# Optimization experiments

Hardware: AMD Instinct MI355X
Metric: run time of the kernel (lower is better)

The kernel has to match this reference:

```python
"""One inference step of a hybrid decoder trunk (DEPTH layers) for a prompt group and a sample group sharing weights.

Per layer (parallel gated branches, Griffin/Hawk-style merge):
  h = rmsnorm(x)
  [u_pool | q | k | v | g_a | g_b] = h @ w_in            (one combined input projection)
  A = multi-scale causal pooling mixer on u_pool (4 channel groups, trailing windows 2/4/8/16)
  B = sliding-window GQA (window 128, QK-norm, NoPE, per-head attention sinks) on q, k, v
  x = x + w_out( sigmoid(g_a) * (A @ w_pool_proj) + sigmoid(g_b) * (B @ w_attn_proj) )
  x = x + SwiGLU(rmsnorm(x))

Inputs:
  x_prompt   (BATCH, SEQ, D_MODEL)        positions 0..SEQ-1
  x_sample   (DEC_BATCH, DEC_SEQ, D_MODEL) positions PAST_LEN..PAST_LEN+DEC_SEQ-1
  cache_k, cache_v (DEPTH, DEC_BATCH, W_BUF, N_KV_HEADS, HEAD_DIM): QK-normed keys / values of the
             last W_BUF = min(WINDOW, PAST_LEN) positions (contiguous window buffer, oldest first)
  state_pool (DEPTH, DEC_BATCH, POOL_BUF, POOL_WIDTH): last POOL_BUF pooling-branch input rows
  weights with a leading DEPTH axis.
Returns (y_prompt, y_sample, new_k_prompt, new_v_prompt, new_pool_prompt,
         new_k_sample, new_v_sample, new_pool_sample):
  y_prompt (BATCH, SEQ, D_MODEL); y_sample (DEC_BATCH, DEC_SEQ, D_MODEL)
  new_k_prompt, new_v_prompt (DEPTH, BATCH, W_BUF, N_KV_HEADS, HEAD_DIM)
  new_pool_prompt (DEPTH, BATCH, POOL_BUF, POOL_WIDTH)
  new_k_sample, new_v_sample (DEPTH, DEC_BATCH, W_BUF, N_KV_HEADS, HEAD_DIM)
  new_pool_sample (DEPTH, DEC_BATCH, POOL_BUF, POOL_WIDTH)
"""
import jax, jax.numpy as jnp
from jax import lax
import numpy as np

D_MODEL = 1024
BATCH = 8
SEQ = 2048
DEPTH = 1
DEC_BATCH = 128
DEC_SEQ = 1
PAST_LEN = 8192

POOL_WINDOWS = (2, 4, 8, 16)
POOL_GROUPS = len(POOL_WINDOWS)
POOL_GROUP_WIDTH = 128
POOL_WIDTH = POOL_GROUPS * POOL_GROUP_WIDTH
POOL_BUF = max(POOL_WINDOWS) - 1
N_HEADS = 8
N_KV_HEADS = 2
HEAD_DIM = 64
GROUP = N_HEADS // N_KV_HEADS
Q_WIDTH = N_HEADS * HEAD_DIM
KV_WIDTH = N_KV_HEADS * HEAD_DIM
WINDOW = 128
BLOCK = WINDOW
D_FF = ((8 * D_MODEL + 3 * 256 - 1) // (3 * 256)) * 256
IN_WIDTH = POOL_WIDTH + Q_WIDTH + 2 * KV_WIDTH + 2 * D_MODEL
EPS = 1e-6
NEG = -1e30


def rms_norm(x, g):
    xf = x.astype(jnp.float32)
    y = xf * lax.rsqrt(jnp.mean(xf * xf, axis=-1, keepdims=True) + EPS)
    return (y * g.astype(jnp.float32)).astype(x.dtype)


def split_in(h, w_in, q_norm, k_norm):
    z = h @ w_in
    idx = np.cumsum([POOL_WIDTH, Q_WIDTH, KV_WIDTH, KV_WIDTH, D_MODEL]).tolist()
    u, q, k, v, ga, gb = jnp.split(z, idx, axis=-1)
    lead = z.shape[:-1]
    q = rms_norm(q.reshape(*lead, N_HEADS, HEAD_DIM), q_norm)
    k = rms_norm(k.reshape(*lead, N_KV_HEADS, HEAD_DIM), k_norm)
    v = v.reshape(*lead, N_KV_HEADS, HEAD_DIM)
    return u, q, k, v, ga, gb


def pool_mix(u_ext, pos, mix_w, scale):
    """u_ext: (N, POOL_BUF + T, POOL_WIDTH), the POOL_BUF preceding rows then the T new rows.
    pos: (T,) absolute positions of the new rows. Trailing mean over min(w, pos+1) rows minus the token."""
    n, _, c = u_ext.shape
    t = pos.shape[0]
    uf = u_ext.astype(jnp.float32)
    cs = jnp.concatenate([jnp.zeros((n, 1, c), jnp.float32), jnp.cumsum(uf, axis=1)], axis=1)
    end = cs[:, POOL_BUF + 1:]
    u_new = uf[:, POOL_BUF:]
    outs = []
    for g, w in enumerate(POOL_WINDOWS):
        sl = slice(g * POOL_GROUP_WIDTH, (g + 1) * POOL_GROUP_WIDTH)
        start = cs[:, POOL_BUF + 1 - w: POOL_BUF + 1 - w + t, sl]
        cnt = jnp.minimum(pos + 1, w).astype(jnp.float32)[None, :, None]
        outs.append((end[..., sl] - start) / cnt - u_new[..., sl])
    y = jnp.stack(outs, axis=2).astype(u_ext.dtype)
    y = jnp.einsum("ntgc,gcd->ntgd", y, mix_w).reshape(n, t, POOL_WIDTH)
    return y * scale


def sink_attention(q, k, v, mask, sinks):
    """q: (N, Tq, N_HEADS, D); k, v: (N, Tk, N_KV_HEADS, D); mask broadcastable to (N, KVH, G, Tq, Tk)."""
    n, tq = q.shape[:2]
    qg = q.reshape(n, tq, N_KV_HEADS, GROUP, HEAD_DIM)
    s = jnp.einsum("nqkgd,nskd->nkgqs", qg, k).astype(jnp.float32) * (HEAD_DIM ** -0.5)
    s = jnp.where(mask, s, NEG)
    sink = sinks.astype(jnp.float32).reshape(N_KV_HEADS, GROUP)[None, :, :, None, None]
    m = jnp.maximum(jnp.max(s, axis=-1, keepdims=True), sink)
    p = jnp.exp(s - m)
    denom = jnp.sum(p, axis=-1, keepdims=True) + jnp.exp(sink - m)
    o = jnp.einsum("nkgqs,nskd->nqkgd", (p / denom).astype(v.dtype), v)
    return o.reshape(n, tq, Q_WIDTH)


def merge_branches(y_pool, y_attn, ga, gb, w_pool_proj, w_attn_proj, w_out):
    merged = jax.nn.sigmoid(ga) * (y_pool @ w_pool_proj) + jax.nn.sigmoid(gb) * (y_attn @ w_attn_proj)
    return merged @ w_out


def swiglu(h, w_gate, w_up, w_down):
    return (jax.nn.silu(h @ w_gate) * (h @ w_up)) @ w_down


def prompt_layer(x, w_buf, norm1, w_in, q_norm, k_norm, sinks, pool_mix_w, pool_scale,
                 w_pool_proj, w_attn_proj, w_out, norm2, w_gate, w_up, w_down):
    b, s, _ = x.shape
    h = rms_norm(x, norm1)
    u, q, k, v, ga, gb = split_in(h, w_in, q_norm, k_norm)
    pos = jnp.arange(s)
    u_ext = jnp.concatenate([jnp.zeros((b, POOL_BUF, POOL_WIDTH), u.dtype), u], axis=1)
    y_pool = pool_mix(u_ext, pos, pool_mix_w, pool_scale)
    nb = s // BLOCK
    qb = q.reshape(b * nb, BLOCK, N_HEADS, HEAD_DIM)

    def band(a):
        ab = a.reshape(b, nb, BLOCK, N_KV_HEADS, HEAD_DIM)
        prev = jnp.concatenate([jnp.zeros_like(ab[:, :1]), ab[:, :-1]], axis=1)
        return jnp.concatenate([prev, ab], axis=2).reshape(b * nb, 2 * BLOCK, N_KV_HEADS, HEAD_DIM)

    kk, vv = band(k), band(v)
    blk = jnp.arange(nb)[:, None]
    qpos = blk * BLOCK + jnp.arange(BLOCK)[None, :]
    kpos = (blk - 1) * BLOCK + jnp.arange(2 * BLOCK)[None, :]
    d = qpos[:, :, None] - kpos[:, None, :]
    mask = (kpos[:, None, :] >= 0) & (d >= 0) & (d <= WINDOW)
    mask = jnp.broadcast_to(mask[None], (b, nb, BLOCK, 2 * BLOCK)).reshape(b * nb, 1, 1, BLOCK, 2 * BLOCK)
    y_attn = sink_attention(qb, kk, vv, mask, sinks).reshape(b, s, Q_WIDTH)
    x = x + merge_branches(y_pool, y_attn, ga, gb, w_pool_proj, w_attn_proj, w_out)
    x = x + swiglu(rms_norm(x, norm2), w_gate, w_up, w_down)
    return x, k[:, s - w_buf:], v[:, s - w_buf:], u[:, s - POOL_BUF:]


def sample_layer(x, cache_k, cache_v, state_pool, norm1, w_in, q_norm, k_norm, sinks, pool_mix_w,
                 pool_scale, w_pool_proj, w_attn_proj, w_out, norm2, w_gate, w_up, w_down):
    _, t, _ = x.shape
    w_buf = cache_k.shape[1]
    h = rms_norm(x, norm1)
    u, q, k, v, ga, gb = split_in(h, w_in, q_norm, k_norm)
    pos = PAST_LEN + jnp.arange(t)
    u_ext = jnp.concatenate([state_pool, u], axis=1)
    y_pool = pool_mix(u_ext, pos, pool_mix_w, pool_scale)
    kk = jnp.concatenate([cache_k, k], axis=1)
    vv = jnp.concatenate([cache_v, v], axis=1)
    kpos = jnp.concatenate([PAST_LEN - w_buf + jnp.arange(w_buf), pos])
    d = pos[:, None] - kpos[None, :]
    mask = ((d >= 0) & (d <= WINDOW))[None, None, None]
    y_attn = sink_attention(q, kk, vv, mask, sinks)
    x = x + merge_branches(y_pool, y_attn, ga, gb, w_pool_proj, w_attn_proj, w_out)
    x = x + swiglu(rms_norm(x, norm2), w_gate, w_up, w_down)
    return x, kk[:, -w_buf:], vv[:, -w_buf:], u_ext[:, -POOL_BUF:]


def setup_inputs(seed: int = 0) -> dict:
    key = jax.random.key(seed)
    ks = jax.random.split(key, 20)
    w_buf = min(WINDOW, PAST_LEN)
    f32 = jnp.float32

    def nrm(k, shape, scale):
        return jax.random.normal(k, shape, f32) * scale

    return {
        "x_prompt": nrm(ks[0], (BATCH, SEQ, D_MODEL), 1.0),
        "x_sample": nrm(ks[1], (DEC_BATCH, DEC_SEQ, D_MODEL), 1.0),
        "cache_k": nrm(ks[2], (DEPTH, DEC_BATCH, w_buf, N_KV_HEADS, HEAD_DIM), 1.0),
        "cache_v": nrm(ks[3], (DEPTH, DEC_BATCH, w_buf, N_KV_HEADS, HEAD_DIM), 1.0),
        "state_pool": nrm(ks[4], (DEPTH, DEC_BATCH, POOL_BUF, POOL_WIDTH), 1.0),
        "norm1": 1.0 + nrm(ks[5], (DEPTH, D_MODEL), 0.05),
        "w_in": nrm(ks[6], (DEPTH, D_MODEL, IN_WIDTH), D_MODEL ** -0.5),
        "q_norm": 1.0 + nrm(ks[7], (DEPTH, HEAD_DIM), 0.05),
        "k_norm": 1.0 + nrm(ks[8], (DEPTH, HEAD_DIM), 0.05),
        "sinks": nrm(ks[9], (DEPTH, N_HEADS), 0.5),
        "pool_mix_w": nrm(ks[10], (DEPTH, POOL_GROUPS, POOL_GROUP_WIDTH, POOL_GROUP_WIDTH), POOL_GROUP_WIDTH ** -0.5),
        "pool_scale": 1.0 + nrm(ks[11], (DEPTH, POOL_WIDTH), 0.1),
        "w_pool_proj": nrm(ks[12], (DEPTH, POOL_WIDTH, D_MODEL), POOL_WIDTH ** -0.5),
        "w_attn_proj": nrm(ks[13], (DEPTH, Q_WIDTH, D_MODEL), Q_WIDTH ** -0.5),
        "w_out": nrm(ks[14], (DEPTH, D_MODEL, D_MODEL), D_MODEL ** -0.5),
        "norm2": 1.0 + nrm(ks[15], (DEPTH, D_MODEL), 0.05),
        "w_gate": nrm(ks[16], (DEPTH, D_MODEL, D_FF), D_MODEL ** -0.5),
        "w_up": nrm(ks[17], (DEPTH, D_MODEL, D_FF), D_MODEL ** -0.5),
        "w_down": nrm(ks[18], (DEPTH, D_FF, D_MODEL), D_FF ** -0.5),
    }


def reference(x_prompt, x_sample, cache_k, cache_v, state_pool, norm1, w_in, q_norm, k_norm, sinks,
              pool_mix_w, pool_scale, w_pool_proj, w_attn_proj, w_out, norm2, w_gate, w_up, w_down):
    w_buf = cache_k.shape[2]
    xp, xs = x_prompt, x_sample
    kp, vp, pp, ksn, vsn, psn = [], [], [], [], [], []
    for l in range(DEPTH):
        shared = (norm1[l], w_in[l], q_norm[l], k_norm[l], sinks[l], pool_mix_w[l], pool_scale[l],
                  w_pool_proj[l], w_attn_proj[l], w_out[l], norm2[l], w_gate[l], w_up[l], w_down[l])
        xp, k_l, v_l, p_l = prompt_layer(xp, w_buf, *shared)
        xs, ks_l, vs_l, ps_l = sample_layer(xs, cache_k[l], cache_v[l], state_pool[l], *shared)
        kp.append(k_l); vp.append(v_l); pp.append(p_l)
        ksn.append(ks_l); vsn.append(vs_l); psn.append(ps_l)
    return (xp, xs, jnp.stack(kp), jnp.stack(vp), jnp.stack(pp), jnp.stack(ksn), jnp.stack(vsn), jnp.stack(psn))
```

## Files before the change

kernel.hip:

```cpp
#include <hip/hip_runtime.h>
#include <hip/hip_cooperative_groups.h>
#include <cstdio>
#include <cstdint>
namespace cg = cooperative_groups;

#define LAS __attribute__((address_space(3)))
typedef unsigned short bf16_t;
typedef short bf16x8 __attribute__((ext_vector_type(8)));
typedef short s16x4 __attribute__((ext_vector_type(4)));
typedef float f32x4 __attribute__((ext_vector_type(4)));
typedef float f32x16 __attribute__((ext_vector_type(16)));
typedef unsigned u32x4 __attribute__((ext_vector_type(4)));
typedef unsigned u32x2 __attribute__((ext_vector_type(2)));

constexpr int D = 1024, SEQ = 2048, NB = 8, MP = NB * SEQ, NS = 128, MV = MP + NS, MPAD = 16640;
constexpr int INW = 3328, FF = 2816, PW = 512;
constexpr int ZC_Q = 512, ZC_K = 1024, ZC_V = 1152, ZC_GA = 1280, ZC_GB = 2304;
constexpr float EPS = 1e-6f;
constexpr float LOG2E = 1.4426950408889634f;
constexpr float C2 = 0.125f * LOG2E;
constexpr size_t O_Y = 0, O_KP = 16908288, O_VP = 17039360, O_PP = 17170432, O_KS = 17231872, O_VS = 19329024, O_PS = 21426176;
constexpr size_t MiB = 1u << 20;
constexpr size_t WS_SUMSQ = 0;
constexpr size_t WS_BAR = 1 * MiB, WS_BAR_BYTES = 16384;
// ... 114 lines not shown
        for (int a = 0; a < 2; ++a)
#pragma unroll
            for (int b = 0; b < 2; ++b)
#pragma unroll
                for (int m = 0; m < 4; ++m)
#pragma unroll
                    for (int n = 0; n < 2; ++n) acc[a][b][m][n] = (f32x4){0.f, 0.f, 0.f, 0.f};
        cur = nxt; cA = nA; cB = nB; ++ui;
        if (wr == 1) PG8_BAR;
    }
    PG8_WAIT_V(0);
    PG8_BAR;
#undef PG8_SA
#undef PG8_SB
#undef PG8_STAGE
#undef PG8_LDA
#undef PG8_LDB
#undef PG8_MMA
#undef PG8_WAIT_V
#undef PG8_WAIT_L
#undef PG8_BAR
#undef PG8_SCHED
}

typedef f32x4 Acc[2][2][4][2];
__device__ __forceinline__ u32x4 pack8(const f32x4 v0, const f32x4 v1) { u32x4 w; w.x = cvt_pk_bf16(v0[0], v0[1]); w.y = cvt_pk_bf16(v0[2], v0[3]); w.z = cvt_pk_bf16(v1[0], v1[1]); w.w = cvt_pk_bf16(v1[2], v1[3]); return w; }

struct EpiZ {
    static constexpr bool HAS_MID = false;
    bf16_t* Z;
    __device__ __forceinline__ void operator()(Acc& acc, const Unit& u, int wr, int wc, int fr, int fq) const {
        int row0 = u.pm * BM + wr * 64 + fr; asm volatile("" : "+v"(row0)); const int col0 = u.pn * BM + wc * 32 + 8 * fq; const bool sig = u.pn >= 5;
#pragma unroll
        for (int ai = 0; ai < 2; ++ai)
#pragma unroll
            for (int m = 0; m < 4; ++m) { bf16_t* rowp = Z + (size_t)(row0 + ai * HALF + m * 16) * INW + col0;
#pragma unroll
                for (int bj = 0; bj < 2; ++bj) { f32x4 v0 = acc[ai][bj][m][0], v1 = acc[ai][bj][m][1];
                    if (sig) {
#pragma unroll
                        for (int e = 0; e < 4; ++e) { v0[e] = fsigmoid(v0[e]); v1[e] = fsigmoid(v1[e]); } }
                    *(u32x4*)(rowp + bj * HALF) = pack8(v0, v1); } }
    }
};
struct EpiBf {
    static constexpr bool HAS_MID = false;
    bf16_t* O; int ldc;
    __device__ __forceinline__ void operator()(Acc& acc, const Unit& u, int wr, int wc, int fr, int fq) const {
        int row0 = u.pm * BM + wr * 64 + fr; asm volatile("" : "+v"(row0)); const int col0 = u.pn * BM + wc * 32 + 8 * fq;
#pragma unroll
        for (int ai = 0; ai < 2; ++ai)
#pragma unroll
            for (int m = 0; m < 4; ++m) { bf16_t* rowp = O + (size_t)(row0 + ai * HALF + m * 16) * ldc + col0;
#pragma unroll
                for (int bj = 0; bj < 2; ++bj) *(u32x4*)(rowp + bj * HALF) = pack8(acc[ai][bj][m][0], acc[ai][bj][m][1]); }
    }
};
struct EpiMerge {
    static constexpr bool HAS_MID = true;
    const bf16_t* Z; bf16_t* O;
    __device__ __forceinline__ void mid(Acc& acc, const Unit& u, int wr, int wc, int fr, int fq) const {
        int row0 = u.pm * BM + wr * 64 + fr; asm volatile("" : "+v"(row0)); const int col0 = u.pn * BM + wc * 32 + 8 * fq;
#pragma unroll
        for (int ai = 0; ai < 2; ++ai)
#pragma unroll
            for (int m = 0; m < 4; ++m) { const bf16_t* zr = Z + (size_t)(row0 + ai * HALF + m * 16) * INW + col0;
#pragma unroll
                for (int bj = 0; bj < 2; ++bj) { const u32x4 a = *(const u32x4*)(zr + ZC_GA + bj * HALF), b = *(const u32x4*)(zr + ZC_GB + bj * HALF);
#pragma unroll
                    for (int e = 0; e < 4; ++e) { const float r0 = bflo(a[e]) * __builtin_amdgcn_rcpf(bflo(b[e])), r1 = bfhi(a[e]) * __builtin_amdgcn_rcpf(bfhi(b[e]));
                        acc[ai][bj][m][e >> 1][(e & 1) * 2] *= r0; acc[ai][bj][m][e >> 1][(e & 1) * 2 + 1] *= r1; } }
                asm volatile("" ::: "memory"); }
    }
    __device__ __forceinline__ void operator()(Acc& acc, const Unit& u, int wr, int wc, int fr, int fq) const {
        int row0 = u.pm * BM + wr * 64 + fr; asm volatile("" : "+v"(row0)); const int col0 = u.pn * BM + wc * 32 + 8 * fq;
#pragma unroll
        for (int ai = 0; ai < 2; ++ai)
#pragma unroll
            for (int m = 0; m < 4; ++m) { const size_t row = (size_t)(row0 + ai * HALF + m * 16); const bf16_t* zr = Z + row * INW + col0; bf16_t* rowp = O + row * D + col0;
#pragma unroll
                for (int bj = 0; bj < 2; ++bj) { const u32x4 b = *(const u32x4*)(zr + ZC_GB + bj * HALF); f32x4 v0 = acc[ai][bj][m][0], v1 = acc[ai][bj][m][1];
                    v0[0] *= bflo(b[0]); v0[1] *= bfhi(b[0]); v0[2] *= bflo(b[1]); v0[3] *= bfhi(b[1]); v1[0] *= bflo(b[2]); v1[1] *= bfhi(b[2]); v1[2] *= bflo(b[3]); v1[3] *= bfhi(b[3]);
                    *(u32x4*)(rowp + bj * HALF) = pack8(v0, v1); } }
    }
};
struct EpiX1 {
    static constexpr bool HAS_MID = false;
    const float* xp; const float* xs; float* out; bf16_t* X1B; float* sumsq;
    __device__ __forceinline__ void operator()(Acc& acc, const Unit& u, int wr, int wc, int fr, int fq) const {
        if (!u.last) return;
        int row0 = u.pm * BM + wr * 64 + fr; asm volatile("" : "+v"(row0)); const int col0 = u.pn * BM + wc * 32 + 8 * fq;
#pragma unroll
        for (int ai = 0; ai < 2; ++ai)
#pragma unroll
            for (int m = 0; m < 4; ++m) { const int row = row0 + ai * HALF + m * 16; const bool valid = row < MV;
                const float* xr = (row < MP ? xp + (size_t)row * D : xs + (size_t)(valid ? row - MP : 0) * D) + col0;
                float ss = 0.f;
#pragma unroll
                for (int bj = 0; bj < 2; ++bj) { f32x4 v0 = acc[ai][bj][m][0], v1 = acc[ai][bj][m][1];
                    if (valid) { v0 += *(const f32x4*)(xr + bj * HALF); v1 += *(const f32x4*)(xr + bj * HALF + 4);
                        *(f32x4*)(out + (size_t)row * D + col0 + bj * HALF) = v0; *(f32x4*)(out + (size_t)row * D + col0 + bj * HALF + 4) = v1; }
                    ss += (v0[0] * v0[0] + v0[1] * v0[1]) + (v0[2] * v0[2] + v0[3] * v0[3]) + (v1[0] * v1[0] + v1[1] * v1[1]) + (v1[2] * v1[2] + v1[3] * v1[3]);
                    *(u32x4*)(X1B + (size_t)row * D + col0 + bj * HALF) = pack8(v0, v1); }
                ss += __shfl_xor(ss, 16); ss += __shfl_xor(ss, 32);
                if (fq == 0) atomicAdd(sumsq + row, ss); }
    }
};
struct EpiAct {
    static constexpr bool HAS_MID = false;
    const float* sumsq; bf16_t* ACT;
    __device__ __forceinline__ void operator()(Acc& acc, const Unit& u, int wr, int wc, int fr, int fq) const {
        int row0 = u.pm * BM + wr * 64 + fr; asm volatile("" : "+v"(row0)); const int col0 = u.pn * HALF + wc * 32 + 8 * fq;
#pragma unroll
        for (int ai = 0; ai < 2; ++ai)
#pragma unroll
            for (int m = 0; m < 4; ++m) { const int row = row0 + ai * HALF + m * 16; const float rstd = __builtin_amdgcn_rsqf(sumsq[row] * (1.0f / D) + EPS);
                f32x4 o[2];
#pragma unroll
                for (int n = 0; n < 2; ++n)
#pragma unroll
                    for (int e = 0; e < 4; ++e) { const float gt = acc[ai][0][m][n][e] * rstd, up = acc[ai][1][m][n][e] * rstd; o[n][e] = gt * up * fsigmoid(gt); }
                *(u32x4*)(ACT + (size_t)row * FF + col0) = pack8(o[0], o[1]); }
    }
};
struct EpiY {
    static constexpr bool HAS_MID = false;
    float* out;
    __device__ __forceinline__ void operator()(Acc& acc, const Unit& u, int wr, int wc, int fr, int fq) const {
        if (!u.last) return;
        int row0 = u.pm * BM + wr * 64 + fr; asm volatile("" : "+v"(row0)); const int col0 = u.pn * BM + wc * 32 + 8 * fq;
#pragma unroll
        for (int ai = 0; ai < 2; ++ai)
#pragma unroll
            for (int m = 0; m < 4; ++m) { const int row = row0 + ai * HALF + m * 16;
                if (row < MV) { float* orow = out + (size_t)row * D + col0;
#pragma unroll
                    for (int bj = 0; bj < 2; ++bj) { const f32x4 a = *(const f32x4*)(orow + bj * HALF), b = *(const f32x4*)(orow + bj * HALF + 4);
                        *(f32x4*)(orow + bj * HALF) = a + acc[ai][bj][m][0]; *(f32x4*)(orow + bj * HALF + 4) = b + acc[ai][bj][m][1]; } } }
    }
};
}

struct SrcPlain { const float* W; int N; __device__ __forceinline__ float operator()(int k, int n) const { return W[(size_t)k * N + n]; } };
struct SrcMix { const float* mix; const float* scale;
    __device__ __forceinline__ float operator()(int k, int n) const { return mix[((size_t)(n >> 7) * 128 + k) * 128 + (n & 127)] * scale[n]; } };
struct SrcCat { const float* wp; const float* wa;
    __device__ __forceinline__ float operator()(int k, int n) const { return k < 512 ? wp[(size_t)k * D + n] : wa[(size_t)(k - 512) * D + n]; } };
struct SrcGU { const float* wg; const float* wu; const float* nrm;
    __device__ __forceinline__ float operator()(int k, int n) const { const int t = n >> 8, j = n & 255, col = 128 * t + (j & 127); const float* w = (const float*)((uintptr_t)wg + (uintptr_t)(j >> 7) * ((uintptr_t)wu - (uintptr_t)wg)); return w[(size_t)k * FF + col] * nrm[k]; } };

template <class Src>
__device__ __forceinline__ void transpose_item(const Src src, bf16_t* WT, int ldk, int nblk, int item, LAS float* scr, int lane) {
    const int kb = item / nblk, nb = item % nblk, k0 = 64 * kb, n0 = 32 * nb;
#pragma unroll 8
    for (int i = 0; i < 32; ++i) { const int kk = 2 * i + (lane >> 5); scr[kk * 33 + (lane & 31)] = src(k0 + kk, n0 + (lane & 31)); }
    LDS_WAIT();
    const int c = lane & 7;
#pragma unroll
    for (int j = 0; j < 4; ++j) { const int n = (lane >> 3) + 8 * j; const LAS float* s = scr + (8 * c) * 33 + n;
        u32x4 o; o.x = cvt_pk_bf16(s[0 * 33], s[1 * 33]); o.y = cvt_pk_bf16(s[2 * 33], s[3 * 33]); o.z = cvt_pk_bf16(s[4 * 33], s[5 * 33]); o.w = cvt_pk_bf16(s[6 * 33], s[7 * 33]);
        *(u32x4*)(WT + (size_t)(n0 + n) * ldk + k0 + 8 * c) = o; }
    LDS_WAIT();
}

struct Args { const float* in[19]; float* out; unsigned char* ws; int ph_lo, ph_hi; };

template <class Epi>
__device__ __forceinline__ void small_gemm(LAS unsigned char* lds, const bf16_t* A, int lda, const bf16_t* Bt, int ldb, int K, int vcu, int G, const Epi& E) {
    const int tid = threadIdx.x, lane = tid & 63, wave = __builtin_amdgcn_readfirstlane(tid >> 6), fr = lane & 15, fq = lane >> 4, rh = wave & 1, ks = wave >> 1;
    const int kq = K >> 2, nsteps = kq >> 5;
    for (int u = vcu; u < 256; u += G) {
        const int r0 = 32 * (u & 3) + 16 * rh, n0 = 16 * (u >> 2);
        const bf16_t* ap = A + (size_t)(r0 + fr) * lda + ks * kq + 8 * fq; const bf16_t* bp = Bt + (size_t)(n0 + fr) * ldb + ks * kq + 8 * fq;
        f32x4 acc = (f32x4){0.f, 0.f, 0.f, 0.f};
#pragma unroll 8
        for (int s = 0; s < nsteps; ++s) { const bf16x8 af = *(const bf16x8*)(ap + 32 * s), bf = *(const bf16x8*)(bp + 32 * s);
            acc = __builtin_amdgcn_mfma_f32_16x16x32_bf16(bf, af, acc, 0, 0, 0); }
        LAS f32x4* red = (LAS f32x4*)lds;
        red[(ks * 2 + rh) * 64 + lane] = acc;
        __syncthreads();
        if (ks == 0) { const f32x4 p0 = red[(0 * 2 + rh) * 64 + lane], p1 = red[(1 * 2 + rh) * 64 + lane], p2 = red[(2 * 2 + rh) * 64 + lane], p3 = red[(3 * 2 + rh) * 64 + lane];
            E(p0, p1, p2, p3, r0 + fr, n0 + 4 * fq, fq); }
        __syncthreads();
    }
}
struct SEpiMerge { const bf16_t* Z; bf16_t* O;
    __device__ __forceinline__ void operator()(f32x4 p0, f32x4 p1, f32x4 p2, f32x4 p3, int n, int c, int fq) const {
        const bf16_t* zr = Z + (size_t)(MP + n) * INW + c; const u32x2 a = *(const u32x2*)(zr + ZC_GA), b = *(const u32x2*)(zr + ZC_GB);
        const f32x4 pool = p0 + p1, attn = p2 + p3;
        u32x2 w; w.x = cvt_pk_bf16(bflo(a.x) * pool[0] + bflo(b.x) * attn[0], bfhi(a.x) * pool[1] + bfhi(b.x) * attn[1]);
        w.y = cvt_pk_bf16(bflo(a.y) * pool[2] + bflo(b.y) * attn[2], bfhi(a.y) * pool[3] + bfhi(b.y) * attn[3]);
        *(u32x2*)(O + (size_t)(MP + n) * D + c) = w; } };
struct SEpiX1 { const float* xs; float* out; bf16_t* X1B; float* sumsq;
    __device__ __forceinline__ void operator()(f32x4 p0, f32x4 p1, f32x4 p2, f32x4 p3, int n, int c, int fq) const {
        const f32x4 v = *(const f32x4*)(xs + (size_t)n * D + c) + ((p0 + p1) + (p2 + p3));
        *(f32x4*)(out + (size_t)(MP + n) * D + c) = v;
        u32x2 w; w.x = cvt_pk_bf16(v[0], v[1]); w.y = cvt_pk_bf16(v[2], v[3]); *(u32x2*)(X1B + (size_t)(MP + n) * D + c) = w;
        float ss = (v[0] * v[0] + v[1] * v[1]) + (v[2] * v[2] + v[3] * v[3]); ss += __shfl_xor(ss, 16); ss += __shfl_xor(ss, 32);
        if (fq == 0) atomicAdd(sumsq + MP + n, ss); } };
struct SEpiY { float* out;
    __device__ __forceinline__ void operator()(f32x4 p0, f32x4 p1, f32x4 p2, f32x4 p3, int n, int c, int fq) const {
        float* o = out + (size_t)(MP + n) * D + c; *(f32x4*)o = *(const f32x4*)o + ((p0 + p1) + (p2 + p3)); } };


__device__ __forceinline__ int crow(int r, int hi) { return (r & 3) + 8 * (r >> 2) + 4 * hi; }
constexpr int KS_STRIDE = 144, VT_STRIDE = 520, LDS_VT = 256 * KS_STRIDE  , LDS_SMP = 73728;

__device__ __forceinline__ void attn_prompt_unit(const Args& a, LAS unsigned char* lds, int unit) {
    const int tid = threadIdx.x, lane = tid & 63, wave = __builtin_amdgcn_readfirstlane(tid >> 6);
    const int kh = unit & 1, qb = (unit >> 1) & 15, b = unit >> 5;
    const bf16_t* Z = (const bf16_t*)(a.ws + WS_Z); bf16_t* YY = (bf16_t*)(a.ws + WS_RB);
    const float* qnw = a.in[7]; const float* knw = a.in[8]; const float* sinks = a.in[9];
    const size_t rowbase = (size_t)b * SEQ; const int key0 = (qb - 1) * 128;
    {
        const int j = tid >> 1, half = tid & 1, pos = key0 + j; float v[32];
        if (pos >= 0) { const u32x4* src = (const u32x4*)(Z + (rowbase + pos) * INW + ZC_K + kh * 64 + 32 * half);
#pragma unroll
            for (int c = 0; c < 4; ++c) { const u32x4 w = src[c];
#pragma unroll
                for (int e = 0; e < 4; ++e) { v[c * 8 + 2 * e] = bflo(w[e]); v[c * 8 + 2 * e + 1] = bfhi(w[e]); } } }
        else {
#pragma unroll
            for (int i = 0; i < 32; ++i) v[i] = 0.f; }
        float ss = 0.f;
#pragma unroll
        for (int i = 0; i < 32; ++i) ss += v[i] * v[i];
        ss += __shfl_xor(ss, 1);
        const float rstd = __builtin_amdgcn_rsqf(ss * (1.0f / 64) + EPS);
#pragma unroll
        for (int c = 0; c < 8; ++c) { const f32x4 w = *(const f32x4*)(knw + 32 * half + 4 * c);
#pragma unroll
            for (int e = 0; e < 4; ++e) v[4 * c + e] = v[4 * c + e] * rstd * w[e]; }
        LAS u32x4* dst = (LAS u32x4*)(lds + j * KS_STRIDE + 64 * half);
#pragma unroll
        for (int c = 0; c < 4; ++c) { u32x4 w;
#pragma unroll
            for (int e = 0; e < 4; ++e) w[e] = cvt_pk_bf16(v[c * 8 + 2 * e], v[c * 8 + 2 * e + 1]);
            dst[c] = w; }
        if (qb == 15 && j >= 128) { float* o = a.out + O_KP + ((size_t)(b * 128 + (j - 128)) * 2 + kh) * 64 + 32 * half;
#pragma unroll
            for (int c = 0; c < 8; ++c) *(f32x4*)(o + 4 * c) = (f32x4){v[4 * c], v[4 * c + 1], v[4 * c + 2], v[4 * c + 3]}; }
    }
#pragma unroll
    for (int i = 0; i < 4; ++i) { const int c = tid + 512 * i, key = c & 255, dch = c >> 8, pos = key0 + key;
        u32x4 w = (u32x4){0u, 0u, 0u, 0u};
        if (pos >= 0) w = *(const u32x4*)(Z + (rowbase + pos) * INW + ZC_V + kh * 64 + 8 * dch);
        LAS bf16_t* vt = (LAS bf16_t*)(lds + LDS_VT) + key;
#pragma unroll
        for (int e = 0; e < 4; ++e) { vt[(8 * dch + 2 * e) * (VT_STRIDE / 2)] = (bf16_t)(w[e] & 0xffffu); vt[(8 * dch + 2 * e + 1) * (VT_STRIDE / 2)] = (bf16_t)(w[e] >> 16); }
        if (qb == 15 && key >= 128) { float* o = a.out + O_VP + ((size_t)(b * 128 + (key - 128)) * 2 + kh) * 64 + 8 * dch;
            *(f32x4*)o = (f32x4){bflo(w[0]), bfhi(w[0]), bflo(w[1]), bfhi(w[1])}; *(f32x4*)(o + 4) = (f32x4){bflo(w[2]), bfhi(w[2]), bflo(w[3]), bfhi(w[3])}; } }
    __syncthreads();
    const int hq = 4 * kh + (wave >> 1), ql = lane & 31, h = lane >> 5;
    const float sink2 = sinks[hq] * LOG2E;
#pragma unroll 1
    for (int gi = 0; gi < 2; ++gi) {
        const int g = 2 * (wave & 1) + gi; const size_t qrow = rowbase + (size_t)qb * 128 + 32 * g + ql;
        bf16x8 qf[4];
        { float v[32]; const bf16_t* qp = Z + qrow * INW + ZC_Q + hq * 64 + 8 * h;
#pragma unroll
            for (int ds = 0; ds < 4; ++ds) { const u32x4 w = *(const u32x4*)(qp + 16 * ds);
#pragma unroll
                for (int e = 0; e < 4; ++e) { v[ds * 8 + 2 * e] = bflo(w[e]); v[ds * 8 + 2 * e + 1] = bfhi(w[e]); } }
            float ss = 0.f;
#pragma unroll
            for (int i = 0; i < 32; ++i) ss += v[i] * v[i];
            ss += __shfl_xor(ss, 32);
            const float sc = __builtin_amdgcn_rsqf(ss * (1.0f / 64) + EPS) * C2;
#pragma unroll
            for (int ds = 0; ds < 4; ++ds) { const f32x4 w0 = *(const f32x4*)(qnw + 16 * ds + 8 * h), w1 = *(const f32x4*)(qnw + 16 * ds + 8 * h + 4); u32x4 p;
                p.x = cvt_pk_bf16(v[ds * 8 + 0] * sc * w0[0], v[ds * 8 + 1] * sc * w0[1]); p.y = cvt_pk_bf16(v[ds * 8 + 2] * sc * w0[2], v[ds * 8 + 3] * sc * w0[3]);
                p.z = cvt_pk_bf16(v[ds * 8 + 4] * sc * w1[0], v[ds * 8 + 5] * sc * w1[1]); p.w = cvt_pk_bf16(v[ds * 8 + 6] * sc * w1[2], v[ds * 8 + 7] * sc * w1[3]);
                qf[ds] = __builtin_bit_cast(bf16x8, p); } }
        f32x16 sc[5];
#pragma unroll
        for (int i = 0; i < 5; ++i) { f32x16 acc = {};
#pragma unroll
            for (int ds = 0; ds < 4; ++ds) { const bf16x8 kf = *(const LAS bf16x8*)(lds + (32 * (g + i) + ql) * KS_STRIDE + 32 * ds + 16 * h);
                acc = __builtin_amdgcn_mfma_f32_32x32x16_bf16(kf, qf[ds], acc, 0, 0, 0); }
            sc[i] = acc; }
        const int qr = 32 * g + ql; float mx = -1e30f;
#pragma unroll
        for (int i = 0; i < 5; ++i)
#pragma unroll
            for (int r = 0; r < 16; ++r) { const int j = 32 * (g + i) + crow(r, h); const bool valid = (j >= qr) && (j <= qr + 128) && (qb > 0 || j >= 128);
                const float s = valid ? sc[i][r] : -1e30f; sc[i][r] = s; mx = fmaxf(mx, s); }
        mx = fmaxf(mx, __shfl_xor(mx, 32));
        const float mref = fmaxf(mx, sink2); float lsum = 0.f;
#pragma unroll
        for (int i = 0; i < 5; ++i)
#pragma unroll
            for (int r = 0; r < 16; ++r) { const float p = __builtin_amdgcn_exp2f(sc[i][r] - mref); sc[i][r] = p; lsum += p; }
        lsum += __shfl_xor(lsum, 32);
        const float inv = 1.0f / (lsum + __builtin_amdgcn_exp2f(sink2 - mref));
        f32x16 o[2]; o[0] = (f32x16){}; o[1] = (f32x16){};
#pragma unroll
        for (int i = 0; i < 5; ++i)
#pragma unroll
            for (int s2 = 0; s2 < 2; ++s2) { u32x4 pw;
#pragma unroll
                for (int e = 0; e < 4; ++e) pw[e] = cvt_pk_bf16(sc[i][8 * s2 + 2 * e], sc[i][8 * s2 + 2 * e + 1]);
                const bf16x8 pf = __builtin_bit_cast(bf16x8, pw);
#pragma unroll
                for (int dt = 0; dt < 2; ++dt) { const LAS unsigned char* vp = lds + LDS_VT + (32 * dt + ql) * VT_STRIDE + 2 * (32 * (g + i) + 16 * s2 + 4 * h);
                    const u32x2 lo = *(const LAS u32x2*)vp, hi2 = *(const LAS u32x2*)(vp + 16);
                    const u32x4 vw = (u32x4){lo.x, lo.y, hi2.x, hi2.y};
                    o[dt] = __builtin_amdgcn_mfma_f32_32x32x16_bf16(__builtin_bit_cast(bf16x8, vw), pf, o[dt], 0, 0, 0); } }
        bf16_t* yp = YY + qrow * D + 512 + hq * 64 + 4 * h;
// ... 89 lines not shown
            if (t >= SEQ - 15) { float* o = a.out + O_PP + ((size_t)b * 15 + (t - (SEQ - 15))) * PW + 128 * g + 16 * ks + 8 * h;
                *(f32x4*)o = (f32x4){u[0], u[1], u[2], u[3]}; *(f32x4*)(o + 4) = (f32x4){u[4], u[5], u[6], u[7]}; }
#pragma unroll
            for (int nt = 0; nt < 4; ++nt) { const bf16x8 bfr = *(const bf16x8*)(WM + (size_t)(128 * g + 32 * nt + row) * 128 + 16 * ks + 8 * h);
                acc[nt] = __builtin_amdgcn_mfma_f32_32x32x16_bf16(af, bfr, acc[nt], 0, 0, 0); }
        }
    } else {
        const int n = r0 - MP + row; const float* st = a.in[4] + (size_t)n * 15 * PW; float* po = a.out + O_PS + (size_t)n * 15 * PW; const float rc = 1.0f / (float)W;
#pragma unroll 1
        for (int ks = 0; ks < 8; ++ks) {
            const int c0 = 128 * g + 16 * ks + 8 * h;
            float s[8], u[8];
            { const u32x4 x = *(const u32x4*)(Z + (size_t)(MP + n) * INW + c0);
#pragma unroll
                for (int e = 0; e < 4; ++e) { u[2 * e] = bflo(x[e]); u[2 * e + 1] = bfhi(x[e]); s[2 * e] = u[2 * e]; s[2 * e + 1] = u[2 * e + 1]; } }
#pragma unroll
            for (int i = 1; i < W; ++i) { const f32x4 x0 = *(const f32x4*)(st + (size_t)(15 - i) * PW + c0), x1 = *(const f32x4*)(st + (size_t)(15 - i) * PW + c0 + 4);
#pragma unroll
                for (int e = 0; e < 4; ++e) { s[e] += x0[e]; s[4 + e] += x1[e]; } }
            *(f32x4*)(po + 14 * PW + c0) = (f32x4){u[0], u[1], u[2], u[3]}; *(f32x4*)(po + 14 * PW + c0 + 4) = (f32x4){u[4], u[5], u[6], u[7]};
            u32x4 y;
#pragma unroll
            for (int e = 0; e < 4; ++e) y[e] = cvt_pk_bf16(s[2 * e] * rc - u[2 * e], s[2 * e + 1] * rc - u[2 * e + 1]);
            const bf16x8 af = __builtin_bit_cast(bf16x8, y);
#pragma unroll
            for (int nt = 0; nt < 4; ++nt) { const bf16x8 bfr = *(const bf16x8*)(WM + (size_t)(128 * g + 32 * nt + row) * 128 + 16 * ks + 8 * h);
                acc[nt] = __builtin_amdgcn_mfma_f32_32x32x16_bf16(af, bfr, acc[nt], 0, 0, 0); }
        }
    }
#pragma unroll
    for (int nt = 0; nt < 4; ++nt)
#pragma unroll
        for (int r = 0; r < 16; ++r) YY[(size_t)(r0 + crow(r, h)) * D + 128 * g + 32 * nt + row] = (bf16_t)(cvt_pk_bf16(acc[nt][r], 0.f) & 0xffffu);
    LDS_WAIT();
}
__device__ __forceinline__ void pool_tasks(const Args& a, LAS unsigned char* lds, int gw, int ngw) {
    const int lane = threadIdx.x & 63, wave = __builtin_amdgcn_readfirstlane(threadIdx.x >> 6);
    LAS unsigned char* wl = lds + wave * 16384;
    constexpr int NT = (MV / 32) * 4, NSB = (NS / 32) * 4;
    for (int p = 0; p * ngw < NT; ++p) {
        const int wt = ((gw + p * (ngw >> 1)) % ngw) + p * ngw;
        if (wt >= NT) continue;
        const int w2 = wt < NSB ? (MP / 32) * 4 + wt : wt - NSB;
        const int blk = w2 >> 2, g = w2 & 3;
        if (g == 0) pool_task<2>(a, wl, blk, 0, lane); else if (g == 1) pool_task<4>(a, wl, blk, 1, lane); else if (g == 2) pool_task<8>(a, wl, blk, 2, lane); else pool_task<16>(a, wl, blk, 3, lane);
    }
}
__device__ __forceinline__ void state_roll(const Args& a, int gtid, int gthreads) {
    const f32x4* src = (const f32x4*)a.in[4]; f32x4* dst = (f32x4*)(a.out + O_PS);
    for (int i0 = gtid; i0 < NS * 1792; i0 += 2 * gthreads) { const int i1 = i0 + gthreads; const bool two = i1 < NS * 1792;
        const int n0 = i0 / 1792, j0 = i0 - n0 * 1792, n1 = two ? i1 / 1792 : 0, j1 = two ? i1 - n1 * 1792 : 0;
        const f32x4 v0 = src[(size_t)n0 * 1920 + 128 + j0], v1 = src[(size_t)n1 * 1920 + 128 + j1];
        dst[(size_t)n0 * 1920 + j0] = v0; if (two) dst[(size_t)n1 * 1920 + j1] = v1; }
}

#define XB_TMO      128
#define XB_XCNT(j)  (256  + 64 * (j))
#define XB_XSUB(j)  (1280 + 64 * (j))
#define XB_XGEN(j)  (2304 + 64 * (j))
#define XB_TOP      3328
#define XB_TOPGEN   3392
#define XCD_BAR_WORDS 3456
#define XB_SPIN_CAP (1u << 18)
__device__ __forceinline__ unsigned xb_ld(unsigned* p)              { return __hip_atomic_load(p, __ATOMIC_RELAXED, __HIP_MEMORY_SCOPE_AGENT); }
__device__ __forceinline__ unsigned xb_add(unsigned* p, unsigned v) { return __hip_atomic_fetch_add(p, v, __ATOMIC_RELAXED, __HIP_MEMORY_SCOPE_AGENT); }
__device__ __forceinline__ unsigned xb_xcc_id() { return (unsigned)__builtin_amdgcn_s_getreg((3 << 11) | 20) & 0xFu; }
#define XB_SPIN(cond, bar) do { unsigned _sp = 0; while (cond) { __builtin_amdgcn_s_sleep(1); \
    if ((++_sp & 255u) == 0u) { if (xb_ld(&(bar)[XB_TMO])) break; if (_sp > XB_SPIN_CAP) { atomicAdd(&(bar)[XB_TMO], 1u); break; } } } } while (0)
struct XcdBarrier { unsigned* bar; unsigned x; volatile LAS unsigned* st; };
__device__ __forceinline__ XcdBarrier xcd_barrier_post(unsigned* bar, volatile LAS unsigned* st) {
    XcdBarrier b; b.bar = bar; b.x = xb_xcc_id(); b.st = st;
    if (threadIdx.x == 0) (void)xb_add(&bar[XB_XCNT(b.x)], 1u);
    return b;
}
__device__ __forceinline__ void xcd_barrier_complete(unsigned* bar, unsigned x, unsigned& nloc, unsigned& nx) {
    const unsigned G = gridDim.x * gridDim.y * gridDim.z;
    unsigned sum, cnt, mine, sp = 0u;
    for (;;) {
        sum = 0u; cnt = 0u; mine = 0u;
#pragma unroll
        for (unsigned j = 0; j < 16; ++j) { const unsigned c = xb_ld(&bar[XB_XCNT(j)]); sum += c; cnt += (c > 0u) ? 1u : 0u; mine = (j == x) ? c : mine; }
        if (sum == G) break;
        __builtin_amdgcn_s_sleep(1);
        if ((++sp & 255u) == 0u) { if (xb_ld(&bar[XB_TMO])) break; if (sp > XB_SPIN_CAP) { atomicAdd(&bar[XB_TMO], 1u); break; } }
    }
    nloc = mine > 0u ? mine : 1u; nx = cnt > 0u ? cnt : 1u;
}
__device__ __forceinline__ void xcd_barrier(const XcdBarrier& b) {
    asm volatile("s_waitcnt vmcnt(0)" ::: "memory");
    __syncthreads();
    if (threadIdx.x == 0) {
        unsigned* bar = b.bar;
        __builtin_amdgcn_s_waitcnt(0);
        unsigned nloc = b.st[0], nx = b.st[1];
        if (nloc == 0u) { xcd_barrier_complete(bar, b.x, nloc, nx); b.st[0] = nloc; b.st[1] = nx; }
        const unsigned old = xb_add(&bar[XB_XSUB(b.x)], 1u);
        const unsigned gen = old / nloc;
        if (old + 1u == (gen + 1u) * nloc) {
            __builtin_amdgcn_fence(__ATOMIC_RELEASE, "agent");
            asm volatile("s_waitcnt vmcnt(0)" ::: "memory");
            const unsigned og = xb_add(&bar[XB_TOP], 1u);
            const unsigned tg = og / nx;
            if (og + 1u == (tg + 1u) * nx) xb_add(&bar[XB_TOPGEN], 1u);
            else XB_SPIN(xb_ld(&bar[XB_TOPGEN]) == tg, bar);
            __builtin_amdgcn_fence(__ATOMIC_ACQUIRE, "agent");
            xb_add(&bar[XB_XGEN(b.x)], 1u);
            asm volatile("s_waitcnt vmcnt(0)" ::: "memory");
        } else {
            XB_SPIN(xb_ld(&bar[XB_XGEN(b.x)]) == gen, bar);
            __builtin_amdgcn_fence(__ATOMIC_ACQUIRE, "agent");
            asm volatile("s_waitcnt vmcnt(0)" ::: "memory");
        }
    }
    __syncthreads();
}

__global__ void __launch_bounds__(512, 2) fwd_megakernel(Args a) {
    extern __shared__ __attribute__((aligned(16))) unsigned char lds_raw[];
    LAS unsigned char* lds = (LAS unsigned char*)lds_raw;
    cg::grid_group grid = cg::this_grid();
    const int tid = threadIdx.x, lane = tid & 63, wave = __builtin_amdgcn_readfirstlane(tid >> 6);
    const int G = gridDim.x, bx = blockIdx.x;
    const int vcu = (G % 8 == 0) ? (bx % 8) * (G / 8) + bx / 8 : bx;
    unsigned char* ws = a.ws;
    bf16_t* WIN = (bf16_t*)(ws + WS_WIN); bf16_t* WMIX = (bf16_t*)(ws + WS_MIX); bf16_t* WCAT = (bf16_t*)(ws + WS_WCAT); bf16_t* WOUT = (bf16_t*)(ws + WS_WOUT);
    bf16_t* WGU = (bf16_t*)(ws + WS_WGU); bf16_t* WDN = (bf16_t*)(ws + WS_WDN);
    bf16_t* RA = (bf16_t*)(ws + WS_RA); bf16_t* RB = (bf16_t*)(ws + WS_RB); bf16_t* Z = (bf16_t*)(ws + WS_Z);
    float* SUMSQ = (float*)(ws + WS_SUMSQ);
    const int lo = a.ph_lo, hi = a.ph_hi;
    if (tid < 2) ((volatile LAS unsigned*)(lds + LDS_MISC))[tid] = 0u;
    __syncthreads();
    XcdBarrier xbar = xcd_barrier_post((unsigned*)(ws + WS_BAR), (volatile LAS unsigned*)(lds + LDS_MISC));
    if (hi < 0) grid.sync();
#ifndef PH_MASK
#define PH_MASK 255
#endif
#define IN(k) (((PH_MASK >> (k)) & 1) && lo <= (k) && (k) < hi)
#ifndef DUP_MASK
#define DUP_MASK 0
#endif
#ifndef SMALL_REP
#define SMALL_REP 0
#endif
#ifndef EXTRA_SYNCS
#define EXTRA_SYNCS 0
#endif
#define REP(k) for (int rep_ = 0; rep_ < 1 + ((DUP_MASK >> (k)) & 1); ++rep_)
#define LASTREP(k) (rep_ == ((DUP_MASK >> (k)) & 1))
#define SEAM(k) do { if (IN(k) && IN((k) + 1)) { xcd_barrier(xbar); for (int xs_ = 0; xs_ < EXTRA_SYNCS; ++xs_) xcd_barrier(xbar); } } while (0)

    if (IN(0)) REP(0) {
        LAS float* scr = (LAS float*)(lds + wave * 16384);
        const int gw = vcu * 8 + wave, NGW = G * 8;
        constexpr int I_IN = 16 * 104, I_MIX = 2 * 16, I_CAT = 16 * 32, I_OUT = 16 * 32, I_GU = 16 * 176, I_DN = 44 * 32;
        constexpr int NITEMS = I_IN + I_MIX + I_CAT + I_OUT + I_GU + I_DN;
        for (int it = gw; it < NITEMS; it += NGW) {
            int r = it;
            if (r < I_IN) { transpose_item(SrcPlain{a.in[6], INW}, WIN, D, 104, r, scr, lane); continue; } r -= I_IN;
            if (r < I_MIX) { transpose_item(SrcMix{a.in[10], a.in[11]}, WMIX, 128, 16, r, scr, lane); continue; } r -= I_MIX;
            if (r < I_CAT) { transpose_item(SrcCat{a.in[12], a.in[13]}, WCAT, D, 32, r, scr, lane); continue; } r -= I_CAT;
            if (r < I_OUT) { transpose_item(SrcPlain{a.in[14], D}, WOUT, D, 32, r, scr, lane); continue; } r -= I_OUT;
            if (r < I_GU) { transpose_item(SrcGU{a.in[16], a.in[17], a.in[15]}, WGU, D, 176, r, scr, lane); continue; } r -= I_GU;
            transpose_item(SrcPlain{a.in[18], D}, WDN, FF, 32, r, scr, lane);
        }
        const float* g1 = a.in[5];
        for (int m = gw; m < MPAD; m += NGW) {
            unsigned long long* o8 = (unsigned long long*)(RA + (size_t)m * D) + lane;
            if (m < MV) {
                const f32x4* xr = (const f32x4*)(m < MP ? a.in[0] + (size_t)m * D : a.in[1] + (size_t)(m - MP) * D) + lane;
                f32x4 v[4]; float s = 0.f;
#pragma unroll
                for (int j = 0; j < 4; ++j) { v[j] = xr[64 * j]; s += (v[j].x * v[j].x + v[j].y * v[j].y) + (v[j].z * v[j].z + v[j].w * v[j].w); }
                const float rstd = __builtin_amdgcn_rsqf(wave_sum(s) * (1.f / D) + EPS);
#pragma unroll
                for (int j = 0; j < 4; ++j) { const f32x4 gg = ((const f32x4*)g1)[lane + 64 * j];
                    o8[64 * j] = (unsigned long long)cvt_pk_bf16(v[j].x * rstd * gg.x, v[j].y * rstd * gg.y) | ((unsigned long long)cvt_pk_bf16(v[j].z * rstd * gg.z, v[j].w * rstd * gg.w) << 32); }
            } else {
#pragma unroll
                for (int j = 0; j < 4; ++j) o8[64 * j] = 0ull;
                unsigned long long* y8 = (unsigned long long*)(RB + (size_t)m * D) + lane;
#pragma unroll
                for (int j = 0; j < 4; ++j) y8[64 * j] = 0ull;
            }
        }
        for (int i = vcu * 512 + tid; i < MPAD; i += G * 512) SUMSQ[i] = 0.f;
    }
    SEAM(0);
    if (IN(1)) {
        pg8::Gemm g{RA, WIN, D, D, D, 0, -1}; pg8::StaticOrder S; S.init(MPAD, INW, G, bx, 1 + ((DUP_MASK >> 1) & 1));
        pg8::gemm_phase(lds, g, S, pg8::EpiZ{Z});
    }
    SEAM(1);
    if (IN(2)) REP(2) {
        state_roll(a, vcu * 512 + tid, G * 512);
        for (int u = vcu; u < 256; u += G) attn_prompt_unit(a, lds, u);
        for (int su = vcu; su < 2 * NS; su += G) attn_sample_unit(a, lds, su);
        pool_tasks(a, lds, vcu * 8 + wave, G * 8);
    }
    SEAM(2);
    if (IN(4)) {
        for (int sr_ = 0; sr_ < 1 + SMALL_REP; ++sr_) small_gemm(lds, RB + (size_t)MP * D, D, WCAT, D, D, vcu, G, SEpiMerge{Z, RA});
        pg8::Gemm g{RB, WCAT, D, D, D, 0, 8}; pg8::StaticOrder S; S.init(MP, D, G, bx, 1 + ((DUP_MASK >> 4) & 1));
        pg8::gemm_phase(lds, g, S, pg8::EpiMerge{Z, RA});
    }
    SEAM(4);
    if (IN(5)) {
        small_gemm(lds, RA + (size_t)MP * D, D, WOUT, D, D, vcu, G, SEpiX1{a.in[1], a.out + O_Y, RB, SUMSQ});
        pg8::Gemm g{RA, WOUT, D, D, D, 0, -1}; pg8::StaticOrder S; S.init(MP, D, G, bx, 1 + ((DUP_MASK >> 5) & 1));
        pg8::gemm_phase(lds, g, S, pg8::EpiX1{a.in[0], a.in[1], a.out + O_Y, RB, SUMSQ});
    }
    SEAM(5);
    if (IN(6)) {
        pg8::Gemm g{RB, WGU, D, D, D, 0, -1}; pg8::StaticOrder S; S.init(MPAD, 2 * FF, G, bx, 1 + ((DUP_MASK >> 6) & 1));
        pg8::gemm_phase(lds, g, S, pg8::EpiAct{SUMSQ, Z});
    }
    SEAM(6);
    if (IN(7)) {
        small_gemm(lds, Z + (size_t)MP * FF, FF, WDN, FF, FF, vcu, G, SEpiY{a.out + O_Y});
        pg8::Gemm g{Z, WDN, FF, FF, FF, 0, -1}; pg8::StaticOrder S; S.init(MP, D, G, bx, 1 + ((DUP_MASK >> 7) & 1));
        pg8::gemm_phase(lds, g, S, pg8::EpiY{a.out + O_Y});
    }
#undef IN
#undef SEAM
}

#ifndef MK_N_LAUNCHES
#define MK_N_LAUNCHES 1
#endif
extern "C" void kernel_launch(void* const* d_in, const int* in_sizes, int n_in, void* d_out, int out_size, void* d_ws, size_t ws_size, hipStream_t stream) {
    static int grid = 0;
    if (grid == 0) {
        int dev = 0, cus = 0, per_cu = 0;
        if (n_in != 19 || ws_size < WS_END) { fprintf(stderr, "kernel_launch: unexpected inputs (n_in %d, ws %zu)\n", n_in, ws_size); grid = -1; return; }
        hipGetDevice(&dev); hipDeviceGetAttribute(&cus, hipDeviceAttributeMultiprocessorCount, dev);
        if (hipFuncSetAttribute((const void*)fwd_megakernel, hipFuncAttributeMaxDynamicSharedMemorySize, LDS_BYTES) != hipSuccess) { fprintf(stderr, "kernel_launch: hipFuncSetAttribute failed\n"); grid = -1; return; }
        if (hipOccupancyMaxActiveBlocksPerMultiprocessor(&per_cu, (const void*)fwd_megakernel, 512, LDS_BYTES) != hipSuccess || per_cu < 1) { fprintf(stderr, "kernel_launch: occupancy query says %d\n", per_cu); per_cu = 1; }
        (void)hipGetLastError();
        grid = cus * 1;
        if (per_cu < 1) grid = -1;
    }
    if (grid < 0) return;
    if (hipMemsetAsync((char*)d_ws + WS_BAR, 0, WS_BAR_BYTES, stream) != hipSuccess) { fprintf(stderr, "kernel_launch: memset failed\n"); return; }
    Args a{};
    for (int i = 0; i < 19; ++i) a.in[i] = (const float*)d_in[i];
    a.out = (float*)d_out; a.ws = (unsigned char*)d_ws;
#if MK_N_LAUNCHES == 1
    a.ph_lo = 0; a.ph_hi = 8;
    void* args[] = {&a};
    hipError_t e = hipLaunchCooperativeKernel((const void*)fwd_megakernel, dim3(grid), dim3(512), args, LDS_BYTES, stream);
    if (e != hipSuccess) fprintf(stderr, "cooperative launch failed: %s (grid %d)\n", hipGetErrorString(e), grid);
#else
    for (int p = 0; p < 8; ++p) { a.ph_lo = p; a.ph_hi = p + 1; hipLaunchKernelGGL(fwd_megakernel, dim3(grid), dim3(512), LDS_BYTES, stream, a); }
#endif
}
```

Measured before the change: 681.0 us.

## Defer later-phase weight transposes into input-GEMM tail and batch loads

Moves the transposes of the merge, output, gate/up and down weights out of the prologue and into phase 1, where they run on workgroups that have fewer GEMM tiles in the static schedule. This fills that load-imbalance gap instead of lengthening the serial prologue. It also batches all 32 global loads per transpose item into registers before the LDS stores, and processes two rmsnorm rows per iteration to overlap their loads. The cost is higher register pressure, and correctness relies on the tail-workgroup calculation matching the StaticOrder assignment.

```diff
diff --git a/kernel.hip b/kernel.hip
--- a/kernel.hip
+++ b/kernel.hip
@@ -290,8 +290,11 @@
 template <class Src>
 __device__ __forceinline__ void transpose_item(const Src src, bf16_t* WT, int ldk, int nblk, int item, LAS float* scr, int lane) {
     const int kb = item / nblk, nb = item % nblk, k0 = 64 * kb, n0 = 32 * nb;
-#pragma unroll 8
-    for (int i = 0; i < 32; ++i) { const int kk = 2 * i + (lane >> 5); scr[kk * 33 + (lane & 31)] = src(k0 + kk, n0 + (lane & 31)); }
+    float tv[32];
+#pragma unroll
+    for (int i = 0; i < 32; ++i) tv[i] = src(k0 + 2 * i + (lane >> 5), n0 + (lane & 31));
+#pragma unroll
+    for (int i = 0; i < 32; ++i) scr[(2 * i + (lane >> 5)) * 33 + (lane & 31)] = tv[i];
     LDS_WAIT();
     const int c = lane & 7;
 #pragma unroll
@@ -687,36 +690,35 @@
     if (IN(0)) REP(0) {
         LAS float* scr = (LAS float*)(lds + wave * 16384);
         const int gw = vcu * 8 + wave, NGW = G * 8;
-        constexpr int I_IN = 16 * 104, I_MIX = 2 * 16, I_CAT = 16 * 32, I_OUT = 16 * 32, I_GU = 16 * 176, I_DN = 44 * 32;
-        constexpr int NITEMS = I_IN + I_MIX + I_CAT + I_OUT + I_GU + I_DN;
-        for (int it = gw; it < NITEMS; it += NGW) {
-            int r = it;
-            if (r < I_IN) { transpose_item(SrcPlain{a.in[6], INW}, WIN, D, 104, r, scr, lane); continue; } r -= I_IN;
-            if (r < I_MIX) { transpose_item(SrcMix{a.in[10], a.in[11]}, WMIX, 128, 16, r, scr, lane); continue; } r -= I_MIX;
-            if (r < I_CAT) { transpose_item(SrcCat{a.in[12], a.in[13]}, WCAT, D, 32, r, scr, lane); continue; } r -= I_CAT;
-            if (r < I_OUT) { transpose_item(SrcPlain{a.in[14], D}, WOUT, D, 32, r, scr, lane); continue; } r -= I_OUT;
-            if (r < I_GU) { transpose_item(SrcGU{a.in[16], a.in[17], a.in[15]}, WGU, D, 176, r, scr, lane); continue; } r -= I_GU;
-            transpose_item(SrcPlain{a.in[18], D}, WDN, FF, 32, r, scr, lane);
+        constexpr int I_IN = 16 * 104, I_MIX = 2 * 16;
+        for (int it = gw; it < I_IN + I_MIX; it += NGW) {
+            if (it < I_IN) transpose_item(SrcPlain{a.in[6], INW}, WIN, D, 104, it, scr, lane);
+            else transpose_item(SrcMix{a.in[10], a.in[11]}, WMIX, 128, 16, it - I_IN, scr, lane);
         }
         const float* g1 = a.in[5];
-        for (int m = gw; m < MPAD; m += NGW) {
-            unsigned long long* o8 = (unsigned long long*)(RA + (size_t)m * D) + lane;
-            if (m < MV) {
-                const f32x4* xr = (const f32x4*)(m < MP ? a.in[0] + (size_t)m * D : a.in[1] + (size_t)(m - MP) * D) + lane;
-                f32x4 v[4]; float s = 0.f;
-#pragma unroll
-                for (int j = 0; j < 4; ++j) { v[j] = xr[64 * j]; s += (v[j].x * v[j].x + v[j].y * v[j].y) + (v[j].z * v[j].z + v[j].w * v[j].w); }
-                const float rstd = __builtin_amdgcn_rsqf(wave_sum(s) * (1.f / D) + EPS);
-#pragma unroll
-                for (int j = 0; j < 4; ++j) { const f32x4 gg = ((const f32x4*)g1)[lane + 64 * j];
-                    o8[64 * j] = (unsigned long long)cvt_pk_bf16(v[j].x * rstd * gg.x, v[j].y * rstd * gg.y) | ((unsigned long long)cvt_pk_bf16(v[j].z * rstd * gg.z, v[j].w * rstd * gg.w) << 32); }
-            } else {
-#pragma unroll
-                for (int j = 0; j < 4; ++j) o8[64 * j] = 0ull;
-                unsigned long long* y8 = (unsigned long long*)(RB + (size_t)m * D) + lane;
-#pragma unroll
-                for (int j = 0; j < 4; ++j) y8[64 * j] = 0ull;
-            }
+        for (int m0 = gw; m0 < MPAD; m0 += 2 * NGW) {
+            f32x4 v[2][4];
+#pragma unroll
+            for (int q = 0; q < 2; ++q) { const int m = m0 + q * NGW;
+                if (m < MV) { const f32x4* xr = (const f32x4*)(m < MP ? a.in[0] + (size_t)m * D : a.in[1] + (size_t)(m - MP) * D) + lane;
+#pragma unroll
+                    for (int j = 0; j < 4; ++j) v[q][j] = xr[64 * j]; }
+                else {
+#pragma unroll
+                    for (int j = 0; j < 4; ++j) v[q][j] = (f32x4){0.f, 0.f, 0.f, 0.f}; } }
+#pragma unroll
+            for (int q = 0; q < 2; ++q) { const int m = m0 + q * NGW;
+                if (m < MPAD) { float sq = 0.f;
+#pragma unroll
+                    for (int j = 0; j < 4; ++j) sq += (v[q][j].x * v[q][j].x + v[q][j].y * v[q][j].y) + (v[q][j].z * v[q][j].z + v[q][j].w * v[q][j].w);
+                    const float rstd = __builtin_amdgcn_rsqf(wave_sum(sq) * (1.f / D) + EPS);
+                    unsigned long long* o8 = (unsigned long long*)(RA + (size_t)m * D) + lane;
+#pragma unroll
+                    for (int j = 0; j < 4; ++j) { const f32x4 gg = ((const f32x4*)g1)[lane + 64 * j];
+                        o8[64 * j] = (unsigned long long)cvt_pk_bf16(v[q][j].x * rstd * gg.x, v[q][j].y * rstd * gg.y) | ((unsigned long long)cvt_pk_bf16(v[q][j].z * rstd * gg.z, v[q][j].w * rstd * gg.w) << 32); }
+                    if (m >= MV) { unsigned long long* y8 = (unsigned long long*)(RB + (size_t)m * D) + lane;
+#pragma unroll
+                        for (int j = 0; j < 4; ++j) y8[64 * j] = 0ull; } } }
         }
         for (int i = vcu * 512 + tid; i < MPAD; i += G * 512) SUMSQ[i] = 0.f;
     }
@@ -724,6 +726,16 @@
     if (IN(1)) {
         pg8::Gemm g{RA, WIN, D, D, D, 0, -1}; pg8::StaticOrder S; S.init(MPAD, INW, G, bx, 1 + ((DUP_MASK >> 1) & 1));
         pg8::gemm_phase(lds, g, S, pg8::EpiZ{Z});
+        { const int maxper = (S.nwg + G - 1) / G, rem = S.nwg - (maxper - 1) * G; const bool all = rem >= G; const int nid = all ? G : G - rem, rk = all ? bx : bx - rem;
+            if (rk >= 0) { LAS float* scr = (LAS float*)(lds + wave * 16384);
+                constexpr int I_CAT = 16 * 32, I_OUT = 16 * 32, I_GU = 16 * 176, I_DN = 44 * 32;
+                for (int it = rk * 8 + wave; it < I_CAT + I_OUT + I_GU + I_DN; it += nid * 8) {
+                    int r = it;
+                    if (r < I_CAT) { transpose_item(SrcCat{a.in[12], a.in[13]}, WCAT, D, 32, r, scr, lane); continue; } r -= I_CAT;
+                    if (r < I_OUT) { transpose_item(SrcPlain{a.in[14], D}, WOUT, D, 32, r, scr, lane); continue; } r -= I_OUT;
+                    if (r < I_GU) { transpose_item(SrcGU{a.in[16], a.in[17], a.in[15]}, WGU, D, 176, r, scr, lane); continue; } r -= I_GU;
+                    transpose_item(SrcPlain{a.in[18], D}, WDN, FF, 32, r, scr, lane);
+                } } }
     }
     SEAM(1);
     if (IN(2)) REP(2) {
```

Result: faster. 657.4 us (-3.5%).
